# Kernel tuning notes

Hardware: AMD Instinct MI355X
Metric: run time of the kernel (lower is better)

## Reference

```python
"""Hybrid autoregressive decoder trunk of DEPTH layers. Each layer is one pre-RMSNorm mixer sub-layer in which two token mixers run in parallel on the same normalised input: (A) stick-breaking attention and (B) native sparse attention (compressed / selected / sliding-window branches). Each mixer output is multiplied by a SiLU gate path of its own width, projected up to D_MODEL, and the two are merged by per-channel sigmoid gates computed from the input. One output projection and a residual add follow.
Inputs: x (BATCH, SEQ, D_MODEL) float32; positions (BATCH, SEQ) int32; per-layer weights stacked on a leading DEPTH axis.
Output: (BATCH, SEQ, D_MODEL).
"""
import jax, jax.numpy as jnp
from jax import lax
import numpy as np

D_MODEL = 1024
BATCH = 16
SEQ = 2048
DEPTH = 4

HEAD_DIM = 64
SB_HEADS = 8
SB_WIDTH = SB_HEADS * HEAD_DIM
NSA_HEADS = 8
NSA_KV_HEADS = 2
NSA_GROUP = NSA_HEADS // NSA_KV_HEADS
NSA_WIDTH = NSA_HEADS * HEAD_DIM
NSA_KV_WIDTH = NSA_KV_HEADS * HEAD_DIM
NSA_BRANCHES = 3
CMP_LEN = 32
CMP_STRIDE = 16
CMP_HIDDEN = 256
SEL_BLOCK = 64
SEL_TOP_N = 8
WINDOW = 512
Q_BLOCK = 128
ROPE_THETA = 10000.0
NORM_EPS = 1e-6
FORCED_BONUS = 1e4
NEG_INF = -1e30

IN_SPLITS = (SB_WIDTH, SB_WIDTH, SB_WIDTH, SB_WIDTH,
             NSA_WIDTH,
             NSA_KV_WIDTH, NSA_KV_WIDTH,
             NSA_KV_WIDTH, NSA_KV_WIDTH,
             NSA_KV_WIDTH, NSA_KV_WIDTH,
             NSA_BRANCHES * NSA_HEADS,
             NSA_WIDTH,
             D_MODEL, D_MODEL)
N_IN = 4 * SB_WIDTH + NSA_WIDTH + 6 * NSA_KV_WIDTH + NSA_BRANCHES * NSA_HEADS + NSA_WIDTH + 2 * D_MODEL


def rms_norm(x, g):
    xf = x.astype(jnp.float32)
    y = xf * lax.rsqrt(jnp.mean(xf * xf, axis=-1, keepdims=True) + NORM_EPS)
    return (y * g.astype(jnp.float32)).astype(x.dtype)


def rope(x, pos):
    half = HEAD_DIM // 2
    inv_freq = ROPE_THETA ** (-jnp.arange(half, dtype=jnp.float32) / half)
    ang = pos.astype(jnp.float32)[:, None, :, None] * inv_freq
    cos, sin = jnp.cos(ang), jnp.sin(ang)
    xf = x.astype(jnp.float32)
    x1, x2 = xf[..., :half], xf[..., half:]
    return jnp.concatenate([x1 * cos - x2 * sin, x2 * cos + x1 * sin], axis=-1).astype(x.dtype)


def split_heads(t, n):
    b, l, _ = t.shape
    return t.reshape(b, l, n, HEAD_DIM).transpose(0, 2, 1, 3)


def merge_heads(t):
    b, n, l, d = t.shape
    return t.transpose(0, 2, 1, 3).reshape(b, l, n * d)


def masked_softmax(s, mask):
    return jax.nn.softmax(jnp.where(mask, s.astype(jnp.float32), NEG_INF), axis=-1)


def stick_breaking_attention(q, k, v):
    s_len = q.shape[2]
    scale = HEAD_DIM ** -0.5
    outs = []
    for i in range(s_len // Q_BLOCK):
        end = (i + 1) * Q_BLOCK
        qb = q[:, :, i * Q_BLOCK:end]
        kb, vb = k[:, :, :end], v[:, :, :end]
        z = jnp.einsum('bhqd,bhkd->bhqk', qb, kb).astype(jnp.float32) * scale
        t = i * Q_BLOCK + jnp.arange(Q_BLOCK)
        s = jnp.arange(end)
        mask = s[None, :] < t[:, None]
        log_1m = jnp.where(mask, jax.nn.log_sigmoid(-z), 0.0)
        between = lax.cumsum(log_1m, axis=3, reverse=True) - log_1m
        w = jnp.where(mask, jnp.exp(jax.nn.log_sigmoid(z) + between), 0.0)
        outs.append(jnp.einsum('bhqk,bhkd->bhqd', w.astype(vb.dtype), vb))
    return jnp.concatenate(outs, axis=2)


def compress_blocks(x, idx, pe, w1, b1, w2):
    blocks = x[:, :, idx] + pe
    flat = blocks.reshape(blocks.shape[:3] + (CMP_LEN * HEAD_DIM,))
    return jax.nn.silu(flat @ w1 + b1) @ w2


def nsa_attention(q, k_cmp, v_cmp, k_slc, v_slc, k_win, v_win, branch_gate, pos,
                  k_cmp_norm_g, cmp_pe, cmp_w1, cmp_b1, cmp_w2):
    b, _, s_len, _ = q.shape
    g_n, r_n = NSA_KV_HEADS, NSA_GROUP
    scale = HEAD_DIM ** -0.5
    t = jnp.arange(s_len)
    qg = q.reshape(b, g_n, r_n, s_len, HEAD_DIM)

    n_cmp = (s_len - CMP_LEN) // CMP_STRIDE + 1
    cmp_start = jnp.arange(n_cmp) * CMP_STRIDE
    idx = cmp_start[:, None] + jnp.arange(CMP_LEN)[None, :]
    kc = compress_blocks(k_cmp, idx, cmp_pe[0], cmp_w1[0], cmp_b1[0], cmp_w2[0])
    vc = compress_blocks(v_cmp, idx, cmp_pe[1], cmp_w1[1], cmp_b1[1], cmp_w2[1])
    kc = rope(rms_norm(kc, k_cmp_norm_g), jnp.mean(pos[:, idx].astype(jnp.float32), axis=-1))
    s_cmp = jnp.einsum('bgrqd,bgcd->bgrqc', qg, kc) * scale
    mask_c = (cmp_start + CMP_LEN - 1)[None, :] <= t[:, None]
    p_cmp = masked_softmax(s_cmp, mask_c) * jnp.any(mask_c, axis=-1)[:, None]
    o_cmp = jnp.einsum('bgrqc,bgcd->bgrqd', p_cmp.astype(vc.dtype), vc)

    n_sel = s_len // SEL_BLOCK
    top_n = min(SEL_TOP_N, n_sel)
    sel_start = jnp.arange(n_sel) * SEL_BLOCK
    overlap = ((cmp_start[:, None] < sel_start[None, :] + SEL_BLOCK)
               & (cmp_start[:, None] + CMP_LEN > sel_start[None, :])).astype(jnp.float32)
    imp = jnp.einsum('bgrqc,cj->bgqj', p_cmp, overlap)
    cur = t // SEL_BLOCK
    j = jnp.arange(n_sel)
    forced = (j[None, :] == 0) | (j[None, :] == cur[:, None]) | (j[None, :] == cur[:, None] - 1)
    imp = jnp.where(sel_start[None, :] <= t[:, None],
                    imp + jnp.where(forced, FORCED_BONUS, 0.0), NEG_INF)
    _, sel_idx = lax.top_k(imp, top_n)

    nb = s_len // Q_BLOCK
    q_blocks = qg.reshape(b, g_n, r_n, nb, Q_BLOCK, HEAD_DIM).transpose(3, 0, 1, 2, 4, 5)
    idx_blocks = sel_idx.reshape(b, g_n, nb, Q_BLOCK, top_n).transpose(2, 0, 1, 3, 4)
    pad = ((0, 0), (0, 0), (WINDOW, 0), (0, 0))
    kw_pad, vw_pad = jnp.pad(k_win, pad), jnp.pad(v_win, pad)
    gather = jax.vmap(jax.vmap(lambda arr, ii: arr[ii]))
    n_keys = top_n * SEL_BLOCK

    def block_step(args):
        qb, ib, i = args
        tq = i * Q_BLOCK + jnp.arange(Q_BLOCK)
        tok = (ib[..., None] * SEL_BLOCK + jnp.arange(SEL_BLOCK)).reshape(b, g_n, Q_BLOCK * n_keys)
        ks = gather(k_slc, tok).reshape(b, g_n, Q_BLOCK, n_keys, HEAD_DIM)
        vs = gather(v_slc, tok).reshape(b, g_n, Q_BLOCK, n_keys, HEAD_DIM)
        tok = tok.reshape(b, g_n, Q_BLOCK, n_keys)
        ss = jnp.einsum('bgrqd,bgqkd->bgrqk', qb, ks) * scale
        ps = masked_softmax(ss, (tok <= tq[:, None])[:, :, None])
        o_s = jnp.einsum('bgrqk,bgqkd->bgrqd', ps.astype(vs.dtype), vs)
        kw = lax.dynamic_slice_in_dim(kw_pad, i * Q_BLOCK, WINDOW + Q_BLOCK, axis=2)
        vw = lax.dynamic_slice_in_dim(vw_pad, i * Q_BLOCK, WINDOW + Q_BLOCK, axis=2)
        p = i * Q_BLOCK - WINDOW + jnp.arange(WINDOW + Q_BLOCK)
        mw = (p[None, :] <= tq[:, None]) & (p[None, :] > tq[:, None] - WINDOW) & (p[None, :] >= 0)
        sw = jnp.einsum('bgrqd,bgkd->bgrqk', qb, kw) * scale
        pw = masked_softmax(sw, mw)
        o_w = jnp.einsum('bgrqk,bgkd->bgrqd', pw.astype(vw.dtype), vw)
        return o_s, o_w

    o_slc, o_win = lax.map(block_step, (q_blocks, idx_blocks, jnp.arange(nb)))
    o_slc = o_slc.transpose(1, 2, 3, 0, 4, 5).reshape(b, g_n, r_n, s_len, HEAD_DIM)
    o_win = o_win.transpose(1, 2, 3, 0, 4, 5).reshape(b, g_n, r_n, s_len, HEAD_DIM)

    gates = jax.nn.sigmoid(branch_gate.astype(jnp.float32)).reshape(b, s_len, NSA_BRANCHES, g_n, r_n)
    gates = gates.transpose(2, 0, 3, 4, 1)[..., None]
    o = gates[0] * o_cmp + gates[1] * o_slc + gates[2] * o_win
    return o.transpose(0, 3, 1, 2, 4).reshape(b, s_len, NSA_WIDTH)


def hybrid_layer(x, pos, norm_g, w_in, q_norm_g, k_norm_g, cmp_pe, cmp_w1, cmp_b1, cmp_w2,
                 w_up_a, w_up_b, w_out):
    h = rms_norm(x, norm_g)
    proj = h @ w_in
    (sb_q, sb_k, sb_v, sb_z, n_q, n_kc, n_vc, n_ks, n_vs, n_kw, n_vw,
     n_gate, n_z, gate_a, gate_b) = jnp.split(proj, list(np.cumsum(IN_SPLITS)[:-1]), axis=-1)

    o_a = stick_breaking_attention(split_heads(sb_q, SB_HEADS), split_heads(sb_k, SB_HEADS),
                                   split_heads(sb_v, SB_HEADS))
    y_a = merge_heads(o_a) * jax.nn.silu(sb_z)

    q = rope(rms_norm(split_heads(n_q, NSA_HEADS), q_norm_g), pos)
    k_slc = rope(rms_norm(split_heads(n_ks, NSA_KV_HEADS), k_norm_g[1]), pos)
    k_win = rope(rms_norm(split_heads(n_kw, NSA_KV_HEADS), k_norm_g[2]), pos)
    o_b = nsa_attention(q, split_heads(n_kc, NSA_KV_HEADS), split_heads(n_vc, NSA_KV_HEADS),
                        k_slc, split_heads(n_vs, NSA_KV_HEADS),
                        k_win, split_heads(n_vw, NSA_KV_HEADS),
                        n_gate, pos, k_norm_g[0], cmp_pe, cmp_w1, cmp_b1, cmp_w2)
    y_b = o_b * jax.nn.silu(n_z)

    merged = jax.nn.sigmoid(gate_a) * (y_a @ w_up_a) + jax.nn.sigmoid(gate_b) * (y_b @ w_up_b)
    return (x + merged @ w_out).astype(x.dtype)


def setup_inputs(seed: int = 0) -> dict:
    key = jax.random.key(seed)
    ks = jax.random.split(key, 14)
    f32 = jnp.float32
    x = jax.random.normal(ks[0], (BATCH, SEQ, D_MODEL), f32)
    offsets = jax.random.randint(ks[1], (BATCH, 1), 0, SEQ, dtype=jnp.int32)
    positions = (jnp.arange(SEQ, dtype=jnp.int32)[None, :] + offsets).astype(jnp.int32)
    norm_g = 1.0 + 0.02 * jax.random.normal(ks[2], (DEPTH, D_MODEL), f32)
    w_in = jax.random.normal(ks[3], (DEPTH, D_MODEL, N_IN), f32) * D_MODEL ** -0.5
    q_norm_g = 1.0 + 0.02 * jax.random.normal(ks[4], (DEPTH, HEAD_DIM), f32)
    k_norm_g = 1.0 + 0.02 * jax.random.normal(ks[5], (DEPTH, NSA_BRANCHES, HEAD_DIM), f32)
    cmp_pe = 0.1 * jax.random.normal(ks[6], (DEPTH, 2, CMP_LEN, HEAD_DIM), f32)
    cmp_w1 = jax.random.normal(ks[7], (DEPTH, 2, CMP_LEN * HEAD_DIM, CMP_HIDDEN), f32) * (CMP_LEN * HEAD_DIM) ** -0.5
    cmp_b1 = 0.01 * jax.random.normal(ks[8], (DEPTH, 2, CMP_HIDDEN), f32)
    cmp_w2 = jax.random.normal(ks[9], (DEPTH, 2, CMP_HIDDEN, HEAD_DIM), f32) * CMP_HIDDEN ** -0.5
    w_up_a = jax.random.normal(ks[10], (DEPTH, SB_WIDTH, D_MODEL), f32) * SB_WIDTH ** -0.5
    w_up_b = jax.random.normal(ks[11], (DEPTH, NSA_WIDTH, D_MODEL), f32) * NSA_WIDTH ** -0.5
    w_out = jax.random.normal(ks[12], (DEPTH, D_MODEL, D_MODEL), f32) * D_MODEL ** -0.5
    return {'x': x, 'positions': positions, 'norm_g': norm_g, 'w_in': w_in,
            'q_norm_g': q_norm_g, 'k_norm_g': k_norm_g, 'cmp_pe': cmp_pe,
            'cmp_w1': cmp_w1, 'cmp_b1': cmp_b1, 'cmp_w2': cmp_w2,
            'w_up_a': w_up_a, 'w_up_b': w_up_b, 'w_out': w_out}


def reference(x, positions, norm_g, w_in, q_norm_g, k_norm_g, cmp_pe, cmp_w1, cmp_b1, cmp_w2,
              w_up_a, w_up_b, w_out):
    for layer in range(DEPTH):
        x = hybrid_layer(x, positions, norm_g[layer], w_in[layer], q_norm_g[layer], k_norm_g[layer],
                         cmp_pe[layer], cmp_w1[layer], cmp_b1[layer], cmp_w2[layer],
                         w_up_a[layer], w_up_b[layer], w_out[layer])
    return x
```

## Files before the change

kernel.hip:

```cpp
#include <hip/hip_runtime.h>
#include <hip/hip_cooperative_groups.h>
#include <cstdio>
#include <cstdint>
namespace cg = cooperative_groups;

typedef unsigned short bf16_t;
typedef short bf16x8 __attribute__((ext_vector_type(8)));
typedef float f32x4 __attribute__((ext_vector_type(4)));
typedef float f32x2 __attribute__((ext_vector_type(2)));
typedef unsigned u32x4 __attribute__((ext_vector_type(4)));
typedef unsigned u32x2 __attribute__((ext_vector_type(2)));
typedef __bf16 bf16x2_t __attribute__((ext_vector_type(2)));

#define DI __device__ __forceinline__
#define MFMA16(a, b, c) __builtin_amdgcn_mfma_f32_16x16x32_bf16((a), (b), (c), 0, 0, 0)

constexpr int D_MODEL = 1024, BATCH = 16, SEQ = 2048, DEPTH = 4, NTOK = BATCH * SEQ;
constexpr int N_IN = 5912, NP = 6144, NT_IN = 24;
constexpr int NTHR = 512;
constexpr int LDX = D_MODEL + 64;
constexpr int NCMP = 127;
constexpr float NORM_EPS = 1e-6f;

DI unsigned pk2(float lo, float hi) { f32x2 v = {lo, hi}; bf16x2_t b = __builtin_convertvector(v, bf16x2_t); return __builtin_bit_cast(unsigned, b); }
DI float bflo(unsigned u) { return __uint_as_float(u << 16); }
DI float bfhi(unsigned u) { return __uint_as_float(u & 0xffff0000u); }
DI float sigmoidf_(float x) { return __builtin_amdgcn_rcpf(1.f + __builtin_amdgcn_exp2f(-1.44269504089f * x)); }
DI float siluf_(float x) { return x * __builtin_amdgcn_rcpf(1.f + __builtin_amdgcn_exp2f(-1.44269504089f * x)); }
DI bf16x8 mk8(u32x4 v) { return __builtin_bit_cast(bf16x8, v); }
DI bf16x8 ld8(const bf16_t* p) { return __builtin_bit_cast(bf16x8, *(const u32x4*)p); }


DI void sincos_acc(float angf, float& sn, float& cs) {
  const double a = (double)angf;
  const double k = rint(a * 0.63661977236758134308);
  const double y = (a - k * 1.57079632679489655800) - k * 6.12323399573676603587e-17;
  const double y2 = y * y;
  const double sp = y * (1.0 + y2 * (-1.0 / 6 + y2 * (1.0 / 120 + y2 * (-1.0 / 5040 + y2 * (1.0 / 362880 + y2 * (-1.0 / 39916800 + y2 * (1.0 / 6227020800.0)))))));
  const double cp = 1.0 + y2 * (-0.5 + y2 * (1.0 / 24 + y2 * (-1.0 / 720 + y2 * (1.0 / 40320 + y2 * (-1.0 / 3628800 + y2 * (1.0 / 479001600.0))))));
  const int q = ((int)k) & 3;
  const double s_ = (q & 1) ? cp : sp, c_ = (q & 1) ? sp : cp;
  sn = (float)((q & 2) ? -s_ : s_);
  cs = (float)(((q + 1) & 2) ? -c_ : c_);
}
DI float inv_freq(int f) { return (float)exp(-(double)f * (9.21034037197618273607 / 32.0)); }

constexpr size_t al256(size_t x) { return (x + 255) & ~(size_t)255; }
constexpr size_t OFF_WT_IN = 0;
constexpr size_t OFF_W1T = OFF_WT_IN + al256((size_t)NP * LDX * 2);
constexpr size_t OFF_W2T = OFF_W1T + al256((size_t)2 * 256 * 2048 * 2);
constexpr size_t OFF_WUPA = OFF_W2T + al256((size_t)2 * 64 * 256 * 2);
constexpr size_t OFF_WUPB = OFF_WUPA + al256((size_t)1024 * 512 * 2);
constexpr size_t OFF_WOUT = OFF_WUPB + al256((size_t)1024 * 512 * 2);
constexpr size_t OFF_B1EFF = OFF_WOUT + al256((size_t)1024 * 1024 * 2);
constexpr size_t OFF_COST = OFF_B1EFF + al256((size_t)DEPTH * 2 * 16 * 256 * 4);
constexpr size_t OFF_SINT = OFF_COST + al256((size_t)NTOK * 32 * 4);
constexpr size_t OFF_COSC = OFF_SINT + al256((size_t)NTOK * 32 * 4);
constexpr size_t OFF_SINC = OFF_COSC + al256((size_t)BATCH * 128 * 32 * 4);
constexpr size_t OFF_XB = OFF_SINC + al256((size_t)BATCH * 128 * 32 * 4);
constexpr size_t OFF_PART = OFF_XB + al256((size_t)NTOK * LDX * 2);
constexpr size_t OFF_SBQ = OFF_PART + al256((size_t)NTOK * 16 * 4);
constexpr size_t OFF_SBK = OFF_SBQ + al256((size_t)NTOK * 512 * 2);
constexpr size_t OFF_SBVT = OFF_SBK + al256((size_t)NTOK * 512 * 2);
constexpr size_t OFF_SBZ = OFF_SBVT + al256((size_t)NTOK * 512 * 2);
constexpr size_t OFF_NQ = OFF_SBZ + al256((size_t)NTOK * 512 * 2);
constexpr size_t OFF_KCR = OFF_NQ + al256((size_t)NTOK * 512 * 2);
constexpr size_t OFF_VCR = OFF_KCR + al256((size_t)NTOK * 128 * 2);
constexpr size_t OFF_KS = OFF_VCR + al256((size_t)NTOK * 128 * 2);
constexpr size_t OFF_VST = OFF_KS + al256((size_t)NTOK * 128 * 2);
constexpr size_t OFF_KW = OFF_VST + al256((size_t)NTOK * 128 * 2);
constexpr size_t OFF_VWT = OFF_KW + al256((size_t)NTOK * 128 * 2);
constexpr size_t OFF_NGATE = OFF_VWT + al256((size_t)NTOK * 128 * 2);
constexpr size_t OFF_NZ = OFF_NGATE + al256((size_t)NTOK * 32 * 4);
constexpr size_t OFF_GA = OFF_NZ + al256((size_t)NTOK * 512 * 2);
constexpr size_t OFF_GB = OFF_GA + al256((size_t)NTOK * 1024 * 2);
constexpr size_t OFF_HID = OFF_GB + al256((size_t)NTOK * 1024 * 2);
constexpr size_t OFF_KC = OFF_HID + al256((size_t)4 * 32 * 256 * 256 * 4);
constexpr size_t OFF_VCT = OFF_KC + al256((size_t)BATCH * 2 * 128 * 64 * 2);
constexpr size_t OFF_QNG = OFF_VCT + al256((size_t)BATCH * 2 * 64 * 128 * 2);
constexpr size_t OFF_KNG = OFF_QNG + al256((size_t)DEPTH * 64 * 4);
constexpr size_t OFF_CTL = OFF_KNG + al256((size_t)DEPTH * 3 * 64 * 4);
constexpr size_t OFF_MFIX_BASE = OFF_CTL + 256;
constexpr size_t OFF_MFIX_OLD = OFF_KNG + al256((size_t)DEPTH * 3 * 64 * 4);
constexpr size_t OFF_MFIX = OFF_MFIX_BASE;
constexpr size_t OFF_DUMMY = OFF_MFIX + 256;
constexpr size_t WS_NEED = OFF_DUMMY + 256;

struct Params {
  const float* x_in; const int* pos; const float* norm_g; const float* w_in; const float* q_norm_g; const float* k_norm_g;
  const float* cmp_pe; const float* cmp_w1; const float* cmp_b1; const float* cmp_w2; const float* w_up_a; const float* w_up_b; const float* w_out;
  float* out; unsigned char* ws;
#define WSBUF(T, name, OFF) DI T* name() const { return (T*)(ws + (OFF)); }
  WSBUF(bf16_t, wt_in, OFF_WT_IN) WSBUF(bf16_t, w1t, OFF_W1T) WSBUF(bf16_t, w2t, OFF_W2T) WSBUF(bf16_t, wupa_t, OFF_WUPA) WSBUF(bf16_t, wupb_t, OFF_WUPB) WSBUF(bf16_t, wout_t, OFF_WOUT)
  WSBUF(float, b1eff, OFF_B1EFF) WSBUF(float, cosT, OFF_COST) WSBUF(float, sinT, OFF_SINT) WSBUF(float, cosC, OFF_COSC) WSBUF(float, sinC, OFF_SINC)
  WSBUF(bf16_t, xb, OFF_XB) WSBUF(float, part, OFF_PART) WSBUF(bf16_t, sbq, OFF_SBQ) WSBUF(bf16_t, sbk, OFF_SBK) WSBUF(bf16_t, sbvt, OFF_SBVT) WSBUF(bf16_t, sbz, OFF_SBZ)
  WSBUF(bf16_t, nq, OFF_NQ) WSBUF(bf16_t, kcr, OFF_KCR) WSBUF(bf16_t, vcr, OFF_VCR) WSBUF(bf16_t, ks, OFF_KS) WSBUF(bf16_t, vst, OFF_VST) WSBUF(bf16_t, kw, OFF_KW) WSBUF(bf16_t, vwt, OFF_VWT)
  WSBUF(float, ngate, OFF_NGATE) WSBUF(bf16_t, nz, OFF_NZ) WSBUF(bf16_t, ga, OFF_GA) WSBUF(bf16_t, gb, OFF_GB) WSBUF(float, hpre, OFF_HID) WSBUF(bf16_t, kc, OFF_KC) WSBUF(bf16_t, vct, OFF_VCT)
  WSBUF(bf16_t, merged, OFF_SBK)
  WSBUF(bf16_t, dummy, OFF_XB)     WSBUF(float, mfix, OFF_MFIX) WSBUF(unsigned, ctl, OFF_CTL)
  WSBUF(float, qng, OFF_QNG) WSBUF(float, kng, OFF_KNG)
};

DI int my_tid() { int t = threadIdx.x; asm volatile("" : "+v"(t)); return t; }
DI Params relaunder(const Params& p0) { Params p = p0; size_t z = 0; asm volatile("" : "+s"(z)); p.ws = p0.ws + z; return p; }

constexpr int TILE_B = 32 * 1024;
constexpr int STAGE_B = 2 * TILE_B;
constexpr int LDS_GEMM_BYTES = 2 * STAGE_B;
typedef __attribute__((address_space(3))) unsigned lds_u32;

DI void g_dma(const bf16_t* __restrict__ base, const unsigned (&off)[8], int ko, unsigned char* stage, int w) {
#pragma unroll
  for (int u = 0; u < 8; ++u)
    __builtin_amdgcn_global_load_lds((const unsigned*)(base + (off[u] + ko)), (lds_u32*)(stage + (w * 8 + u) * 1024), 16, 0, 0);
}
#define G_LDA(dst, ih, ks) _Pragma("unroll") for (int i = 0; i < 4; ++i) dst[i] = mk8(*(const u32x4*)(stage + ra + (((ih) * 4 + i) * 2 + (ks)) * 1024))
#define G_LDB(dst, ks) _Pragma("unroll") for (int j = 0; j < 4; ++j) dst[j] = mk8(*(const u32x4*)(stage + TILE_B + rb + (j * 2 + (ks)) * 1024))
#define G_MMA(ih, A, B) do { _Pragma("unroll") for (int i = 0; i < 4; ++i) _Pragma("unroll") for (int j = 0; j < 4; ++j) acc[(ih) * 4 + i][j] = MFMA16(A[i], B[j], acc[(ih) * 4 + i][j]); } while (0)
DI void g_compute(const unsigned char* stage, int ra, int rb, f32x4 (&acc)[8][4]) {
  bf16x8 b0[4], b1[4], a0[4], a1[4];
  G_LDB(b0, 0); G_LDA(a0, 0, 0);
  __builtin_amdgcn_sched_barrier(0);
  G_LDA(a1, 1, 0);
  G_MMA(0, a0, b0);
  __builtin_amdgcn_sched_barrier(0);
  G_LDB(b1, 1); G_LDA(a0, 0, 1);
  G_MMA(1, a1, b0);
  __builtin_amdgcn_sched_barrier(0);
  G_LDA(a1, 1, 1);
  G_MMA(0, a0, b1);
  __builtin_amdgcn_sched_barrier(0);
  G_MMA(1, a1, b1);
  __builtin_amdgcn_sched_barrier(0);
}

DI void gemm_core(const bf16_t* __restrict__ Ag, long lda, const bf16_t* __restrict__ Bg, long ldb, int K,
                  bf16_t* ldsb, f32x4 (&acc)[8][4], int kstep = 64, bool pre = false, const bf16_t* nAg = nullptr, const bf16_t* nBg = nullptr) {
  unsigned char* lds = (unsigned char*)ldsb;
  const int tid = my_tid(), lane = tid & 63, w = __builtin_amdgcn_readfirstlane(tid >> 6), wa = w >> 2, wb = w & 3, qi = lane & 15, quad = lane >> 4;
  const bf16_t* base = w >= 4 ? Bg : Ag; const int ld = (int)(w >= 4 ? ldb : lda);
  const bf16_t* nbase = nAg ? (w >= 4 ? nBg : nAg) : base;
  unsigned off[8];
#pragma unroll
  for (int u = 0; u < 8; ++u) { const int blk = (w & 3) * 8 + u, rg = blk >> 1, kh = blk & 1; off[u] = (unsigned)((rg * 16 + (lane >> 2)) * ld + kh * 32 + (lane & 3) * 8); }
  const int ra = (wa * 8) * 2 * 1024 + (qi * 4 + quad) * 16, rb = (wb * 4) * 2 * 1024 + (qi * 4 + quad) * 16;
  unsigned char* buf0 = lds; unsigned char* buf1 = lds + STAGE_B;
  const int KT = K >> 6;
  if (!pre) {
    g_dma(base, off, 0, buf0, w);
    asm volatile("s_waitcnt vmcnt(0)" ::: "memory");
    __syncthreads();
  }
  for (int kt = 0; kt < KT; kt += 2) {
    g_dma(base, off, (kt + 1) * kstep, buf1, w);
    g_compute(buf0, ra, rb, acc);
    asm volatile("s_waitcnt vmcnt(0)" ::: "memory");
    __syncthreads();
    const bool last = kt + 2 >= KT;
    g_dma(last ? nbase : base, off, last ? 0 : (kt + 2) * kstep, buf0, w);
    g_compute(buf1, ra, rb, acc);
    asm volatile("s_waitcnt vmcnt(0)" ::: "memory");
    __syncthreads();
  }
}

DI void zero_acc(f32x4 (&acc)[8][4]) {
#pragma unroll
  for (int i = 0; i < 8; ++i)
#pragma unroll
    for (int j = 0; j < 4; ++j) acc[i][j] = (f32x4){0.f, 0.f, 0.f, 0.f};
}

struct Slot { int xcd, slot; };
DI bool tile_order(const Slot sl, int it, int nN, int& mt, int& nt) {
  const int xcd = sl.xcd, slot = sl.slot, SL = gridDim.x >> 3;
  const int q = slot + it * SL, per = 8 * nN;
  if (q >= 2 * per) return false;
  const int mg = q / per, e = q - mg * per;
  nt = e >> 3; mt = xcd * 16 + mg * 8 + (e & 7);
  return true;
}

DI int inmap(int c) {
  if (c < 1024) return c;
  if (c < 1536) return c + 512;
  if (c < 2048) return c + 512;
  if (c < 2304) return c + 512;
  if (c < 2432) return c + 512;
  if (c < 2560) return c + 640;
  if (c < 3072) return c + 792;
  if (c < 4096) return c + 792;
  if (c < 5120) return c + 792;
  if (c < 5376) return c < 5144 ? c - 1792 : -1;
  if (c < 5888) return c - 4352;
  if (c < 6016) return c - 2944;
  return c - 2816;
}

DI void tr_tile(const float* __restrict__ src, int ld, int K, int k0, int n0, bool use_map, const float* __restrict__ scale, bf16_t* __restrict__ dst, int ldd, float* tile) {
  const int tid = my_tid();
  {
    const int nl = tid & 63, kk = tid >> 6;
    int n = n0 + nl; asm volatile("" : "+v"(n));
    const int sc = use_map ? inmap(n) : n;
#pragma unroll
    for (int r = 0; r < 8; ++r) {
      const int k = k0 + r * 8 + kk;
      float v = 0.f;
      if (sc >= 0) { v = src[(long)k * ld + sc]; if (scale) v *= scale[k]; }
      tile[(r * 8 + kk) * 65 + nl] = v;
    }
  }
  __syncthreads();
  {
    const int nl = tid >> 3, ks = tid & 7;
    unsigned o[4];
#pragma unroll
    for (int e = 0; e < 4; ++e) o[e] = pk2(tile[(ks * 8 + 2 * e) * 65 + nl], tile[(ks * 8 + 2 * e + 1) * 65 + nl]);
    *(u32x4*)(dst + (long)(n0 + nl) * ldd + k0 + ks * 8) = (u32x4){o[0], o[1], o[2], o[3]};
  }
  __syncthreads();
}

DI void tr_job(const float* src, int ld, int K, int N, bool use_map, const float* scale, bf16_t* dst, int ldd, float* tile) {
  const int nk = K >> 6, nn = N >> 6;
  for (int t = blockIdx.x; t < nk * nn; t += gridDim.x) tr_tile(src, ld, K, (t % nk) * 64, (t / nk) * 64, use_map, scale, dst, ldd, tile);
}

DI void convert_weights(const Params& p0, int l, unsigned char* lds, int which) {
  const Params p = relaunder(p0);
  float* tile = (float*)lds;
  if (which & 1) {
    tr_job(p.w_in + (long)l * D_MODEL * N_IN, N_IN, D_MODEL, NP, true, p.norm_g + l * D_MODEL, p.wt_in(), LDX, tile);
    for (int kv = 0; kv < 2; ++kv) {
      tr_job(p.cmp_w1 + (long)(l * 2 + kv) * 2048 * 256, 256, 2048, 256, false, nullptr, p.w1t() + (long)kv * 256 * 2048, 2048, tile);
      tr_job(p.cmp_w2 + (long)(l * 2 + kv) * 256 * 64, 64, 256, 64, false, nullptr, p.w2t() + (long)kv * 64 * 256, 256, tile);
    }
    tr_job(p.w_up_a + (long)l * 512 * 1024, 1024, 512, 1024, false, nullptr, p.wupa_t(), 512, tile);
    tr_job(p.w_up_b + (long)l * 512 * 1024, 1024, 512, 1024, false, nullptr, p.wupb_t(), 512, tile);
  }
  if (which & 2) tr_job(p.w_out + (long)l * 1024 * 1024, 1024, 1024, 1024, false, nullptr, p.wout_t(), 1024, tile);
}

DI void phase_prologue(const Params& p, unsigned char* lds) {
  const int tid = my_tid();
  convert_weights(p, 0, lds, 3);
  {
    const int lane = tid & 63;
    for (int wi = blockIdx.x * 8 + (tid >> 6); wi < DEPTH * 2 * 16 * 4; wi += gridDim.x * 8) {
      const int jq = wi & 3, kq = (wi >> 2) & 15, it = wi >> 6;
      const float* w1 = p.cmp_w1 + (long)it * 2048 * 256 + (long)kq * 128 * 256 + jq * 64 + lane; const float* pe = p.cmp_pe + (long)it * 2048 + kq * 128;
      float s0 = kq == 0 ? p.cmp_b1[it * 256 + jq * 64 + lane] : 0.f, s1 = 0.f, s2 = 0.f, s3 = 0.f;
#pragma unroll 4
      for (int k = 0; k < 128; k += 4) {
        s0 += pe[k] * w1[(long)k * 256]; s1 += pe[k + 1] * w1[(long)(k + 1) * 256]; s2 += pe[k + 2] * w1[(long)(k + 2) * 256]; s3 += pe[k + 3] * w1[(long)(k + 3) * 256];
      }
      p.b1eff()[(it * 16 + kq) * 256 + jq * 64 + lane] = (s0 + s1) + (s2 + s3);
    }
  }
  if (blockIdx.x == 1 && tid < DEPTH * 3) {
    const int l = tid / 3, br = tid % 3;
    float mq = 0.f, mk = 0.f;
    for (int d = 0; d < 64; ++d) { mq = fmaxf(mq, fabsf(p.q_norm_g[l * 64 + d])); mk = fmaxf(mk, fabsf(p.k_norm_g[(l * 3 + br) * 64 + d])); }
    p.mfix()[l * 4 + br] = 8.f * 1.44269504089f * mq * mk * 1.02f + 0.25f;
  }
  if (blockIdx.x == 0) { for (int i = tid; i < DEPTH * 64; i += NTHR) p.qng()[i] = p.q_norm_g[i]; for (int i = tid; i < DEPTH * 192; i += NTHR) p.kng()[i] = p.k_norm_g[i]; }
  const long gtid = (long)blockIdx.x * NTHR + tid, gn = (long)gridDim.x * NTHR;
  for (long i = gtid; i < (long)NTOK * 32; i += gn) {
    const int f = (int)(i & 31); const long tok = i >> 5;
    const float ang = (float)p.pos[tok] * inv_freq(f);
    float sn, cs; sincos_acc(ang, sn, cs);
    p.cosT()[i] = cs; p.sinT()[i] = sn;
  }
  for (long i = gtid; i < (long)BATCH * 128 * 32; i += gn) {
    const int f = (int)(i & 31); const int c = (int)((i >> 5) & 127); const int b = (int)(i >> 12);
    float cs = 1.f, sn = 0.f;
    if (c < NCMP) {
      float sum = 0.f;
      for (int k = 0; k < 32; ++k) sum += (float)p.pos[b * SEQ + c * 16 + k];
      const float ang = (sum * (1.f / 32.f)) * inv_freq(f);
      sincos_acc(ang, sn, cs);
    }
    p.cosC()[i] = cs; p.sinC()[i] = sn;
  }
  const int lane = tid & 63;
  for (long row = (long)blockIdx.x * 8 + (tid >> 6); row < NTOK; row += (long)gridDim.x * 8) {
    const float* xr = p.x_in + row * D_MODEL; bf16_t* xo = p.xb() + row * LDX;
    float ss = 0.f;
#pragma unroll
    for (int u = 0; u < 4; ++u) {
      const f32x4 v = *(const f32x4*)(xr + u * 256 + lane * 4);
      ss += v[0] * v[0] + v[1] * v[1] + v[2] * v[2] + v[3] * v[3];
      *(u32x2*)(xo + u * 256 + lane * 4) = (u32x2){pk2(v[0], v[1]), pk2(v[2], v[3])};
    }
#pragma unroll
    for (int o = 32; o >= 1; o >>= 1) ss += __shfl_xor(ss, o);
    if (lane < 8) p.part()[row * 16 + lane] = lane == 0 ? ss : 0.f;
  }
}

DI void phaseA_epilogue(const Params& p, int layer, int mt, int nt, const f32x4 (&acc)[8][4], const float* rs_s) {
  const int tid = my_tid(), lane = tid & 63, w = tid >> 6, wa = w >> 2, wb = w & 3, qi = lane & 15, quad = lane >> 4;
  if (nt >= 21) {
    bf16_t* dstb; int nh, head;
    if (nt < 23) { dstb = p.sbvt(); nh = 8; head = (nt - 21) * 4 + wb; } else if (wb < 2) { dstb = p.vst(); nh = 2; head = wb; } else { dstb = p.vwt(); nh = 2; head = wb - 2; }
    const int tok0 = mt * 256, b = tok0 >> 11, s0 = (tok0 & 2047) + wa * 128 + quad * 4;
#pragma unroll
    for (int i = 0; i < 8; ++i) {
      const int tl = wa * 128 + i * 16 + quad * 4;
      const float r0 = rs_s[tl], r1 = rs_s[tl + 1], r2 = rs_s[tl + 2], r3 = rs_s[tl + 3];
#pragma unroll
      for (int j = 0; j < 4; ++j) {
        const int d = j * 16 + qi;
        const f32x4 v = acc[i][j];
        const int sq = s0 + i * 16;
        bf16_t* dst = dstb + (long)(b * nh + head) * 64 * SEQ + (long)(sq >> 5) * 2048 + d * 32 + (sq & 31);
        *(u32x2*)dst = (u32x2){pk2(v[0] * r0, v[1] * r1), pk2(v[2] * r2, v[3] * r3)};
      }
    }
    return;
  }
  const bool headtype = nt < 4 || (nt >= 6 && nt < 10);
#pragma unroll
  for (int j = 0; j < 4; ++j) {
    const int tl = wb * 64 + j * 16 + qi; const long tok = (long)mt * 256 + tl; const int b = (int)(tok >> 11), sq = (int)(tok & 2047);
    const float rs = rs_s[tl];
    if (headtype) {
#pragma unroll
      for (int ih = 0; ih < 2; ++ih) {
        const int hit = wa * 2 + ih;
        f32x4 v[4];
#pragma unroll
        for (int i = 0; i < 4; ++i) v[i] = acc[ih * 4 + i][j] * rs;
// ... 438 lines not shown
      const float v = (ph[kt][0] + ph[kt][1]) + (ph[kt][2] + ph[kt][3]) + extra;
      const int j = 4 * kt + quad;
      const bool forced = j == 0 || j == cur || j == cur - 1;
      imp[kt] = j <= cur ? v + (forced ? 1e4f : 0.f) : -1e30f;
    }
  }
  unsigned selmask = 0;
  {
    int rank[8];
#pragma unroll
    for (int kt = 0; kt < 8; ++kt) rank[kt] = 0;
#pragma unroll 1
    for (int q2 = 0; q2 < 4; ++q2)
#pragma unroll
      for (int k2 = 0; k2 < 8; ++k2) {
        const float ov = __shfl(imp[k2], qi + 16 * q2);
#pragma unroll
        for (int kt = 0; kt < 8; ++kt) {
          const bool before = k2 < kt || (k2 == kt && q2 < quad);
          rank[kt] += (ov > imp[kt] || (ov == imp[kt] && before)) ? 1 : 0;
        }
      }
#pragma unroll
    for (int kt = 0; kt < 8; ++kt) if (rank[kt] < 8 && 4 * kt + quad <= cur) selmask |= 1u << (4 * kt + quad);
    selmask |= __shfl_xor(selmask, 16); selmask |= __shfl_xor(selmask, 32);
  }

  unsigned umall = selmask;
  umall |= __shfl_xor(umall, 1); umall |= __shfl_xor(umall, 2); umall |= __shfl_xor(umall, 4); umall |= __shfl_xor(umall, 8);
  umall = __builtin_amdgcn_readfirstlane(umall);
  const int wv = my_tid() >> 6;
  unsigned* umw = (unsigned*)(lds + NSA_UMW); int* blist = (int*)(lds + NSA_BLIST);
  if (lane == 0) umw[wv] = umall;
  bf16x8 qf[4][2];
#pragma unroll
  for (int hh = 0; hh < 4; ++hh) {
    const bf16_t* qp = p.nq() + ((long)(b * 8 + g * 4 + hh) * SEQ + t) * 64 + quad * 8;
    qf[hh][0] = ld8(qp); qf[hh][1] = ld8(qp + 32);
  }
  float gate[3][4];
#pragma unroll
  for (int br = 1; br < 3; ++br) { const f32x4 gv = *(const f32x4*)(p.ngate() + tok * 32 + br * 8 + g * 4); gate[br][0] = gv[0]; gate[br][1] = gv[1]; gate[br][2] = gv[2]; gate[br][3] = gv[3]; }
  f32x4 O[4][4]; float m[4], l[4];
#pragma unroll
  for (int hh = 0; hh < 4; ++hh) { m[hh] = on_s ? -1e30f : mf_s; l[hh] = 0.f;
#pragma unroll
    for (int dt = 0; dt < 4; ++dt) O[hh][dt] = (f32x4){0.f, 0.f, 0.f, 0.f}; }
  __syncthreads();
  int nb;
  {
    unsigned ub = 0;
#pragma unroll
    for (int i = 0; i < 8; ++i) ub |= umw[i];
    nb = __builtin_popcount(ub);
    if (my_tid() < 32) { if ((ub >> my_tid()) & 1u) blist[__builtin_popcount(ub & ((1u << my_tid()) - 1u))] = my_tid(); }
    __syncthreads();
    nsa_branch<0>(p.ks() + (long)bg * SEQ * 64, p.vst() + (long)bg * 64 * SEQ, lds, nb, t, cur, selmask, umall, qf, O, m, l, on_s);
    nsa_finish<false>(lo, O, m, l, gate[1], nullptr, nullptr, on_w ? -1e30f : mf_w);
  }
  {
    const int cur0 = (t0 >> 7) * 2, jlo = cur0 >= 8 ? cur0 - 8 : 0;
    nb = cur0 + 2 - jlo;
    if (my_tid() < nb) blist[my_tid()] = jlo + my_tid();
    __syncthreads();
    nsa_branch<1>(p.kw() + (long)bg * SEQ * 64, p.vwt() + (long)bg * 64 * SEQ, lds, nb, t, cur, selmask, umall, qf, O, m, l, on_w);
    nsa_finish<true>(lo, O, m, l, gate[2], p.nz() + tok * 512 + g * 256 + quad * 4, ybase + tok * 512 + g * 256 + quad * 4, 0.f);
  }
  __syncthreads();
}

DI void phaseC(const Params& p0, int layer, unsigned char* lds, bool probe) {
  const int NITEM = BATCH * 2 * 16;
  for (int it = blockIdx.x; it < NITEM; it += gridDim.x) {
    const Params p = relaunder(p0);
    const int qt = 15 - (it >> 5), bg = it & 31;
    nsa_wave(p, layer, bg >> 1, bg & 1, qt * 128 + (my_tid() >> 6) * 16, lds, probe ? p.dummy() : p.nz());
  }
}

DI void phaseD(const Params& p0, const Slot sl, int layer, unsigned char* lds) {
  const Params p = relaunder(p0);
  bf16_t* gl = (bf16_t*)lds;
  int mt, nt;
  for (int it = 0; tile_order(sl, it, 4, mt, nt); ++it) {
#pragma unroll 1
    for (int which = 0; which < 2; ++which) {
      const bf16_t* Wg = (which ? p.wupb_t() : p.wupa_t()) + ((long)nt * 256) * 512;
      const bf16_t* Yg = (which ? p.nz() : p.sbz()) + (long)mt * 256 * 512;
      const bf16_t* Gg = which ? p.gb() : p.ga();
      int mt2 = mt, nt2 = nt; bool more = true;
      if (which) more = tile_order(sl, it + 1, 4, mt2, nt2);
      const bf16_t* Wn = more ? (which ? p.wupa_t() : p.wupb_t()) + ((long)nt2 * 256) * 512 : Wg;
      const bf16_t* Yn = more ? (which ? p.sbz() : p.nz()) + (long)mt2 * 256 * 512 : Yg;
      f32x4 acc[8][4]; zero_acc(acc);
      gemm_core(Wg, 512, Yg, 512, 512, gl, acc, 64, it > 0 || which, Wn, Yn);
      const int tid = my_tid(), lane = tid & 63, w = tid >> 6, wa = w >> 2, wb = w & 3, qi = lane & 15, quad = lane >> 4;
#pragma unroll
      for (int j = 0; j < 4; ++j) {
        const long tok = (long)mt * 256 + wb * 64 + j * 16 + qi;
#pragma unroll
        for (int i = 0; i < 8; ++i) {
          const long off = tok * 1024 + nt * 256 + wa * 128 + i * 16 + quad * 4;
          const u32x2 xg = *(const u32x2*)(Gg + off);
          const f32x4 v = acc[i][j];
          float o0 = bflo(xg[0]) * v[0], o1 = bfhi(xg[0]) * v[1], o2 = bflo(xg[1]) * v[2], o3 = bfhi(xg[1]) * v[3];
          if (which) { const u32x2 a = *(const u32x2*)(p.merged() + off); o0 += bflo(a[0]); o1 += bfhi(a[0]); o2 += bflo(a[1]); o3 += bfhi(a[1]); }
          *(u32x2*)(p.merged() + off) = (u32x2){pk2(o0, o1), pk2(o2, o3)};
          if ((i & 3) == 3) asm volatile("" ::: "memory");
        }
      }
    }
  }
}

DI void phaseE(const Params& p0, const Slot sl, int layer, unsigned char* lds, const float* xsrc) {
  const Params p = relaunder(p0);
  bf16_t* gl = (bf16_t*)lds;
  int mt, nt;
  for (int it = 0; tile_order(sl, it, 4, mt, nt); ++it) {
    f32x4 acc[8][4]; zero_acc(acc);
    int mt2, nt2;
    const bool more = tile_order(sl, it + 1, 4, mt2, nt2);
    const bf16_t* Wg = p.wout_t() + ((long)nt * 256) * 1024; const bf16_t* Mg = p.merged() + (long)mt * 256 * 1024;
    gemm_core(Wg, 1024, Mg, 1024, 1024, gl, acc, 64, it > 0, more ? p.wout_t() + ((long)nt2 * 256) * 1024 : Wg, more ? p.merged() + (long)mt2 * 256 * 1024 : Mg);
    const int tid = my_tid(), lane = tid & 63, w = tid >> 6, wa = w >> 2, wb = w & 3, qi = lane & 15, quad = lane >> 4;
#pragma unroll
    for (int j = 0; j < 4; ++j) {
      const long tok = (long)mt * 256 + wb * 64 + j * 16 + qi;
      float ss = 0.f;
#pragma unroll
      for (int i = 0; i < 8; ++i) {
        const long off = tok * 1024 + nt * 256 + wa * 128 + i * 16 + quad * 4;
        const f32x4 xo = *(const f32x4*)(xsrc + off);
        const f32x4 xn = xo + acc[i][j];
        *(f32x4*)(p.out + off) = xn;
        *(u32x2*)(p.xb() + off + tok * (LDX - D_MODEL)) = (u32x2){pk2(xn[0], xn[1]), pk2(xn[2], xn[3])};
        ss += xn[0] * xn[0] + xn[1] * xn[1] + xn[2] * xn[2] + xn[3] * xn[3];
      }
      ss += __shfl_xor(ss, 16); ss += __shfl_xor(ss, 32);
      if (quad == 0) p.part()[tok * 16 + nt * 2 + wa] = ss;
    }
  }
}

#ifndef STOP_AFTER
#define STOP_AFTER 0
#endif
constexpr int LDS_BYTES = LDS_GEMM_BYTES + 1024;

__global__ void __launch_bounds__(512) hybrid_megakernel(Params p) {
  extern __shared__ __attribute__((aligned(16))) unsigned char lds[];
  cg::grid_group grid = cg::this_grid();
  __shared__ int s_xcc, s_rank, s_ok;
  if (threadIdx.x == 0) {
    const unsigned xcc = (unsigned)__builtin_amdgcn_s_getreg((3 << 11) | 20) & 7u;
    s_xcc = (int)xcc; s_rank = (int)atomicAdd(p.ctl() + xcc, 1u);
  }
  phase_prologue(p, lds);
  grid.sync();
  if (threadIdx.x == 0) {
    int ok = 1;
    for (int i = 0; i < 8; ++i) ok &= (__hip_atomic_load(p.ctl() + i, __ATOMIC_RELAXED, __HIP_MEMORY_SCOPE_AGENT) == (gridDim.x >> 3));
    s_ok = ok;
  }
  __syncthreads();
  const Slot sl = {s_ok ? s_xcc : (int)(blockIdx.x & 7), s_ok ? s_rank : (int)(blockIdx.x >> 3)};
  for (int layer = 0; layer < DEPTH; ++layer) {
    if (layer > 0) convert_weights(p, layer, lds, 2);
    if (STOP_AFTER != 0 && STOP_AFTER == layer * 10) return;
    phaseA(p, sl, layer, lds);
    grid.sync();
#ifdef PROBE_A
    phaseA(p, sl, layer, lds, PROBE_A >= 2 ? PROBE_A : 0);
    grid.sync();
#endif
    if (STOP_AFTER == layer * 10 + 1) return;
#ifdef PROBE_B
    phaseB(p, layer, lds, true);
    grid.sync();
#endif
    phaseB(p, layer, lds, false);
    grid.sync();
    phaseB2(p, layer, lds);
    grid.sync();
    if (STOP_AFTER == layer * 10 + 2) return;
#ifdef PROBE_C
    phaseC(p, layer, lds, true);
    grid.sync();
#endif
    phaseC(p, layer, lds, false);
    grid.sync();
    if (STOP_AFTER == layer * 10 + 3) return;
    phaseD(p, sl, layer, lds);
    grid.sync();
#ifdef PROBE_D
    phaseD(p, sl, layer, lds);
    grid.sync();
#endif
    if (STOP_AFTER == layer * 10 + 4) return;
    if (layer == 0) phaseE(p, sl, layer, lds, p.x_in); else phaseE(p, sl, layer, lds, p.out);
    if (layer + 1 < DEPTH) convert_weights(p, layer + 1, lds, 1);
    if (layer + 1 < DEPTH) grid.sync();
    if (STOP_AFTER == layer * 10 + 5) return;
  }
}

extern "C" void kernel_launch(void* const* d_in, const int* in_sizes, int n_in, void* d_out, int out_size,
                              void* d_ws, size_t ws_size, hipStream_t stream) {
  static int grid_blocks = 0;
  if (!grid_blocks) {
    int dev = 0, cus = 0, per_cu = 0;
    (void)hipGetDevice(&dev);
    (void)hipDeviceGetAttribute(&cus, hipDeviceAttributeMultiprocessorCount, dev);
    if (hipFuncSetAttribute((const void*)hybrid_megakernel, hipFuncAttributeMaxDynamicSharedMemorySize, LDS_BYTES) != hipSuccess) fprintf(stderr, "hipFuncSetAttribute(max dynamic LDS) failed\n");
    (void)hipOccupancyMaxActiveBlocksPerMultiprocessor(&per_cu, hybrid_megakernel, NTHR, LDS_BYTES);
    (void)hipGetLastError();
    if (per_cu > 1) per_cu = 1;
    if (per_cu < 1) per_cu = 1;
    grid_blocks = (cus * per_cu) & ~7;
  }
  Params a{};
  a.x_in = (const float*)d_in[0]; a.pos = (const int*)d_in[1]; a.norm_g = (const float*)d_in[2]; a.w_in = (const float*)d_in[3];
  a.q_norm_g = (const float*)d_in[4]; a.k_norm_g = (const float*)d_in[5]; a.cmp_pe = (const float*)d_in[6]; a.cmp_w1 = (const float*)d_in[7];
  a.cmp_b1 = (const float*)d_in[8]; a.cmp_w2 = (const float*)d_in[9]; a.w_up_a = (const float*)d_in[10]; a.w_up_b = (const float*)d_in[11];
  a.w_out = (const float*)d_in[12];
  a.out = (float*)d_out; a.ws = (unsigned char*)d_ws;
  if (WS_NEED > ws_size) { fprintf(stderr, "workspace too small: need %zu have %zu\n", (size_t)WS_NEED, ws_size); return; }
  (void)hipMemsetAsync((unsigned char*)d_ws + OFF_CTL, 0, 256, stream);
  void* args[] = {&a};
  hipError_t e = hipLaunchCooperativeKernel((void*)hybrid_megakernel, dim3(grid_blocks), dim3(NTHR), args, LDS_BYTES, stream);
  if (e != hipSuccess) fprintf(stderr, "cooperative launch failed: %s (grid %d)\n", hipGetErrorString(e), grid_blocks);
}
```

Measured before the change: 5.348 ms.

## Replace cooperative grid.sync with hierarchical per-XCD atomic barrier

Swaps each grid-wide cooperative-groups sync in the layer loop for a custom two-level barrier. Blocks first arrive on a per-XCD counter, and only the last block per XCD touches a global counter, so cross-die atomic traffic and sync latency should drop. It adds spin loops with a timeout escape and relies on correct acquire/release fences. A timeout break could silently drop synchronization.

```diff
diff --git a/kernel.hip b/kernel.hip
--- a/kernel.hip
+++ b/kernel.hip
@@ -84,7 +84,8 @@
 constexpr size_t OFF_MFIX_OLD = OFF_KNG + al256((size_t)DEPTH * 3 * 64 * 4);
 constexpr size_t OFF_MFIX = OFF_MFIX_BASE;
 constexpr size_t OFF_DUMMY = OFF_MFIX + 256;
-constexpr size_t WS_NEED = OFF_DUMMY + 256;
+constexpr size_t OFF_BAR = OFF_DUMMY + 256;
+constexpr size_t WS_NEED = OFF_BAR + 3456 * 4;
 
 struct Params {
   const float* x_in; const int* pos; const float* norm_g; const float* w_in; const float* q_norm_g; const float* k_norm_g;
@@ -179,6 +180,69 @@
   const int mg = q / per, e = q - mg * per;
   nt = e >> 3; mt = xcd * 16 + mg * 8 + (e & 7);
   return true;
+}
+
+
+#define XB_TMO      128
+#define XB_XCNT(j)  (256  + 64 * (j))
+#define XB_XSUB(j)  (1280 + 64 * (j))
+#define XB_XGEN(j)  (2304 + 64 * (j))
+#define XB_TOP      3328
+#define XB_TOPGEN   3392
+#define XCD_BAR_WORDS 3456
+#define XB_SPIN_CAP (1u << 18)
+#define LAS __attribute__((address_space(3)))
+DI unsigned xb_ld(unsigned* p)              { return __hip_atomic_load(p, __ATOMIC_RELAXED, __HIP_MEMORY_SCOPE_AGENT); }
+DI unsigned xb_add(unsigned* p, unsigned v) { return __hip_atomic_fetch_add(p, v, __ATOMIC_RELAXED, __HIP_MEMORY_SCOPE_AGENT); }
+DI unsigned xb_xcc_id() { return (unsigned)__builtin_amdgcn_s_getreg((3 << 11) | 20) & 0xFu; }
+#define XB_SPIN(cond, bar) do { unsigned _sp = 0; while (cond) { __builtin_amdgcn_s_sleep(1); \
+    if ((++_sp & 255u) == 0u) { if (xb_ld(&(bar)[XB_TMO])) break; if (_sp > XB_SPIN_CAP) { atomicAdd(&(bar)[XB_TMO], 1u); break; } } } } while (0)
+struct XcdBarrier { unsigned* bar; unsigned x; volatile LAS unsigned* st; };
+DI XcdBarrier xcd_barrier_post(unsigned* bar, volatile LAS unsigned* st) {
+  XcdBarrier b; b.bar = bar; b.x = xb_xcc_id(); b.st = st;
+  if (threadIdx.x == 0) (void)xb_add(&bar[XB_XCNT(b.x)], 1u);
+  return b;
+}
+DI void xcd_barrier_complete(unsigned* bar, unsigned x, unsigned& nloc, unsigned& nx) {
+  const unsigned G = gridDim.x * gridDim.y * gridDim.z;
+  unsigned sum, cnt, mine, sp = 0u;
+  for (;;) {
+    sum = 0u; cnt = 0u; mine = 0u;
+#pragma unroll
+    for (unsigned j = 0; j < 16; ++j) { const unsigned c = xb_ld(&bar[XB_XCNT(j)]); sum += c; cnt += (c > 0u) ? 1u : 0u; mine = (j == x) ? c : mine; }
+    if (sum == G) break;
+    __builtin_amdgcn_s_sleep(1);
+    if ((++sp & 255u) == 0u) { if (xb_ld(&bar[XB_TMO])) break; if (sp > XB_SPIN_CAP) { atomicAdd(&bar[XB_TMO], 1u); break; } }
+  }
+  nloc = mine > 0u ? mine : 1u; nx = cnt > 0u ? cnt : 1u;
+}
+DI void xcd_barrier(const XcdBarrier& b) {
+  asm volatile("s_waitcnt vmcnt(0)" ::: "memory");
+  __syncthreads();
+  if (threadIdx.x == 0) {
+    unsigned* bar = b.bar;
+    __builtin_amdgcn_s_waitcnt(0);
+    unsigned nloc = b.st[0], nx = b.st[1];
+    if (nloc == 0u) { xcd_barrier_complete(bar, b.x, nloc, nx); b.st[0] = nloc; b.st[1] = nx; }
+    const unsigned old = xb_add(&bar[XB_XSUB(b.x)], 1u);
+    const unsigned gen = old / nloc;
+    if (old + 1u == (gen + 1u) * nloc) {
+      __builtin_amdgcn_fence(__ATOMIC_RELEASE, "agent");
+      asm volatile("s_waitcnt vmcnt(0)" ::: "memory");
+      const unsigned og = xb_add(&bar[XB_TOP], 1u);
+      const unsigned tg = og / nx;
+      if (og + 1u == (tg + 1u) * nx) xb_add(&bar[XB_TOPGEN], 1u);
+      else XB_SPIN(xb_ld(&bar[XB_TOPGEN]) == tg, bar);
+      __builtin_amdgcn_fence(__ATOMIC_ACQUIRE, "agent");
+      xb_add(&bar[XB_XGEN(b.x)], 1u);
+      asm volatile("s_waitcnt vmcnt(0)" ::: "memory");
+    } else {
+      XB_SPIN(xb_ld(&bar[XB_XGEN(b.x)]) == gen, bar);
+      __builtin_amdgcn_fence(__ATOMIC_ACQUIRE, "agent");
+      asm volatile("s_waitcnt vmcnt(0)" ::: "memory");
+    }
+  }
+  __syncthreads();
 }
 
 DI int inmap(int c) {
@@ -923,6 +987,10 @@
   extern __shared__ __attribute__((aligned(16))) unsigned char lds[];
   cg::grid_group grid = cg::this_grid();
   __shared__ int s_xcc, s_rank, s_ok;
+  __shared__ unsigned s_bar[4];
+  if (threadIdx.x == 0) { s_bar[0] = 0u; s_bar[1] = 0u; }
+  __syncthreads();
+  const XcdBarrier xb = xcd_barrier_post((unsigned*)(p.ws + OFF_BAR), (volatile LAS unsigned*)s_bar);
   if (threadIdx.x == 0) {
     const unsigned xcc = (unsigned)__builtin_amdgcn_s_getreg((3 << 11) | 20) & 7u;
     s_xcc = (int)xcc; s_rank = (int)atomicAdd(p.ctl() + xcc, 1u);
@@ -940,38 +1008,38 @@
     if (layer > 0) convert_weights(p, layer, lds, 2);
     if (STOP_AFTER != 0 && STOP_AFTER == layer * 10) return;
     phaseA(p, sl, layer, lds);
-    grid.sync();
+    xcd_barrier(xb);
 #ifdef PROBE_A
     phaseA(p, sl, layer, lds, PROBE_A >= 2 ? PROBE_A : 0);
-    grid.sync();
+    xcd_barrier(xb);
 #endif
     if (STOP_AFTER == layer * 10 + 1) return;
 #ifdef PROBE_B
     phaseB(p, layer, lds, true);
-    grid.sync();
+    xcd_barrier(xb);
 #endif
     phaseB(p, layer, lds, false);
-    grid.sync();
+    xcd_barrier(xb);
     phaseB2(p, layer, lds);
-    grid.sync();
+    xcd_barrier(xb);
     if (STOP_AFTER == layer * 10 + 2) return;
 #ifdef PROBE_C
     phaseC(p, layer, lds, true);
-    grid.sync();
+    xcd_barrier(xb);
 #endif
     phaseC(p, layer, lds, false);
-    grid.sync();
+    xcd_barrier(xb);
     if (STOP_AFTER == layer * 10 + 3) return;
     phaseD(p, sl, layer, lds);
-    grid.sync();
+    xcd_barrier(xb);
 #ifdef PROBE_D
     phaseD(p, sl, layer, lds);
-    grid.sync();
+    xcd_barrier(xb);
 #endif
     if (STOP_AFTER == layer * 10 + 4) return;
     if (layer == 0) phaseE(p, sl, layer, lds, p.x_in); else phaseE(p, sl, layer, lds, p.out);
     if (layer + 1 < DEPTH) convert_weights(p, layer + 1, lds, 1);
-    if (layer + 1 < DEPTH) grid.sync();
+    if (layer + 1 < DEPTH) xcd_barrier(xb);
     if (STOP_AFTER == layer * 10 + 5) return;
   }
 }
@@ -998,6 +1066,7 @@
   a.out = (float*)d_out; a.ws = (unsigned char*)d_ws;
   if (WS_NEED > ws_size) { fprintf(stderr, "workspace too small: need %zu have %zu\n", (size_t)WS_NEED, ws_size); return; }
   (void)hipMemsetAsync((unsigned char*)d_ws + OFF_CTL, 0, 256, stream);
+  (void)hipMemsetAsync((unsigned char*)d_ws + OFF_BAR, 0, 3456 * 4, stream);
   void* args[] = {&a};
   hipError_t e = hipLaunchCooperativeKernel((void*)hybrid_megakernel, dim3(grid_blocks), dim3(NTHR), args, LDS_BYTES, stream);
   if (e != hipSuccess) fprintf(stderr, "cooperative launch failed: %s (grid %d)\n", hipGetErrorString(e), grid_blocks);
```

After: 4.967 ms. 7.1% less time.
